# Kernel tuning notes

Hardware: AMD Instinct MI355X
Metric: run time of the kernel (lower is better)

## Reference

```python
import math
import jax
import jax.numpy as jnp
from jax import lax

D_MODEL = 1024
BATCH = 16
SEQ = 256
DEPTH = 2
DEC_BATCH = 2
DEC_SEQ = 1024
PAST_LEN = 256

GRID_W = 64
N_EVEN = (DEPTH + 1) // 2
N_ODD = DEPTH // 2

ATTN_HEADS = 8
ATTN_KV_HEADS = 2
HEAD_DIM = 64
ROPE_THETA = 10000.0
Q_BLOCK = 128
ATTN_Q_DIM = ATTN_HEADS * HEAD_DIM
ATTN_KV_DIM = ATTN_KV_HEADS * HEAD_DIM

SSD_HEADS = 8
SSD_HEAD_DIM = 64
SSD_D_INNER = SSD_HEADS * SSD_HEAD_DIM
SSD_GROUPS = 2
SSD_STATE = 64
SSD_CONV_K = 5
SSD_CHUNK = 128
SSD_CONV_DIM = SSD_D_INNER + 2 * SSD_GROUPS * SSD_STATE

AB_IN_DIM = ATTN_Q_DIM + 2 * ATTN_KV_DIM + SSD_D_INNER + SSD_CONV_DIM + 2 * SSD_HEADS
AB_SPLITS = (ATTN_Q_DIM, ATTN_Q_DIM + ATTN_KV_DIM, ATTN_Q_DIM + 2 * ATTN_KV_DIM,
             ATTN_Q_DIM + 2 * ATTN_KV_DIM + SSD_D_INNER,
             ATTN_Q_DIM + 2 * ATTN_KV_DIM + SSD_D_INNER + SSD_CONV_DIM)
AB_MIX_DIM = ATTN_Q_DIM + SSD_D_INNER

RWKV_HEAD_DIM = 64
RWKV_HEADS = D_MODEL // RWKV_HEAD_DIM
R_DECAY = 64
R_AAA = 64
R_GATE = 128

FFN_DIM = (((8 * D_MODEL + 2) // 3 + 255) // 256) * 256

RMS_EPS = 1e-6
GN_EPS = 64e-5
L2_EPS = 1e-12
F32 = jnp.float32


def rmsnorm(x, g, eps=RMS_EPS):
    xf = x.astype(F32)
    y = xf * lax.rsqrt(jnp.mean(xf * xf, axis=-1, keepdims=True) + eps)
    return (y * g.astype(F32)).astype(x.dtype)


def ada_params(cvec, w, b):
    m = jnp.einsum('...d,de->...e', jax.nn.silu(cvec), w) + b
    return jnp.split(m[..., None, :], 6, axis=-1)


def modulate(h, shift, scale):
    return h * (1 + scale) + shift


def swiglu(h, w_gate, w_up, w_down):
    hid = jax.nn.silu(jnp.einsum('btd,df->btf', h, w_gate)) * jnp.einsum('btd,df->btf', h, w_up)
    return jnp.einsum('btf,fd->btd', hid, w_down)


def grid_rope(n_tokens):
    rows = n_tokens // GRID_W
    row = jnp.repeat(jnp.arange(rows, dtype=F32), GRID_W)
    col = jnp.tile(jnp.arange(GRID_W, dtype=F32), rows)
    n_freq = HEAD_DIM // 4
    inv_freq = ROPE_THETA ** (-jnp.arange(n_freq, dtype=F32) / n_freq)
    ang = jnp.concatenate([row[:, None] * inv_freq, col[:, None] * inv_freq], axis=-1)
    return jnp.cos(ang), jnp.sin(ang)


def apply_rope(x, cos, sin):
    xf = x.astype(F32)
    x1, x2 = jnp.split(xf, 2, axis=-1)
    c = cos[None, :, None, :]
    s = sin[None, :, None, :]
    return jnp.concatenate([x1 * c - x2 * s, x1 * s + x2 * c], axis=-1).astype(x.dtype)


def block_attention(q, k, v):
    b, n, nh, d = q.shape
    kvh = k.shape[2]
    grp = nh // kvh
    nb = n // Q_BLOCK
    qb = jnp.moveaxis(q.reshape(b, nb, Q_BLOCK, kvh, grp, d), 1, 0)
    scale = d ** -0.5

    def one_block(qblk):
        s = jnp.einsum('bqkgd,bskd->bkgqs', qblk, k).astype(F32) * scale
        p = jax.nn.softmax(s, axis=-1).astype(v.dtype)
        return jnp.einsum('bkgqs,bskd->bqkgd', p, v)

    o = lax.map(one_block, qb)
    return jnp.moveaxis(o, 0, 1).reshape(b, n, nh * d)


def centred_dwconv(x, w, b):
    pad = SSD_CONV_K // 2
    n = x.shape[1]
    xp = jnp.pad(x, ((0, 0), (pad, pad), (0, 0)))
    y = b
    for i in range(SSD_CONV_K):
        y = y + xp[:, i:i + n] * w[i]
    return y


def ssd_chunked(x, dt, A, bm, cm, h0):
    b, n, nh, hp = x.shape
    ng, ns = bm.shape[2], bm.shape[3]
    L = SSD_CHUNK
    nc = n // L
    bh = jnp.repeat(bm.astype(F32), nh // ng, axis=2).reshape(b, nc, L, nh, ns)
    ch = jnp.repeat(cm.astype(F32), nh // ng, axis=2).reshape(b, nc, L, nh, ns)
    xdt = (x.astype(F32) * dt[..., None]).reshape(b, nc, L, nh, hp)
    a_cs = jnp.cumsum((dt * A).reshape(b, nc, L, nh), axis=2)
    lower = jnp.tril(jnp.ones((L, L), dtype=bool))[None, None, :, :, None]
    seg = jnp.exp(jnp.where(lower, a_cs[:, :, :, None, :] - a_cs[:, :, None, :, :], -jnp.inf))
    scores = jnp.einsum('bclhn,bcshn->bclsh', ch, bh) * seg
    y_diag = jnp.einsum('bclsh,bcshp->bclhp', scores, xdt)
    decay_end = jnp.exp(a_cs[:, :, -1:, :] - a_cs)
    chunk_states = jnp.einsum('bclhn,bclhp->bchpn', bh * decay_end[..., None], xdt)
    chunk_decay = jnp.exp(a_cs[:, :, -1, :])

    def carry_step(h, inp):
        st, dec = inp
        return h * dec[:, :, None, None] + st, h

    h_final, h_in = lax.scan(carry_step, h0.astype(F32),
                             (jnp.moveaxis(chunk_states, 1, 0), jnp.moveaxis(chunk_decay, 1, 0)))
    h_in = jnp.moveaxis(h_in, 0, 1)
    y_off = jnp.einsum('bclhn,bchpn->bclhp', ch * jnp.exp(a_cs)[..., None], h_in)
    return (y_diag + y_off).reshape(b, n, nh, hp), h_final


def mixer_ab(h, w_in, w_out, q_g, k_g, conv_w, conv_b, dt_bias, a_log, d_skip, ssd_g,
             rope, ctx_k, ctx_v, h0_f, h0_b):
    b, n, _ = h.shape
    proj = jnp.einsum('btd,de->bte', h, w_in)
    q, k, v, z, xbc, dt = jnp.split(proj, AB_SPLITS, axis=-1)
    q = rmsnorm(q.reshape(b, n, ATTN_HEADS, HEAD_DIM), q_g)
    k = rmsnorm(k.reshape(b, n, ATTN_KV_HEADS, HEAD_DIM), k_g)
    v = v.reshape(b, n, ATTN_KV_HEADS, HEAD_DIM)
    if rope is not None:
        q = apply_rope(q, rope[0], rope[1])
        k = apply_rope(k, rope[0], rope[1])
    if ctx_k is None:
        keys, vals = k, v
    else:
        keys = jnp.concatenate([ctx_k.astype(k.dtype), k], axis=1)
        vals = jnp.concatenate([ctx_v.astype(v.dtype), v], axis=1)
    attn = block_attention(q, keys, vals)
    xbc = jax.nn.silu(centred_dwconv(xbc, conv_w, conv_b))
    xs, bm, cm = jnp.split(xbc, [SSD_D_INNER, SSD_D_INNER + SSD_GROUPS * SSD_STATE], axis=-1)
    xs = xs.reshape(b, n, SSD_HEADS, SSD_HEAD_DIM)
    bm = bm.reshape(b, n, SSD_GROUPS, SSD_STATE)
    cm = cm.reshape(b, n, SSD_GROUPS, SSD_STATE)
    dt = jax.nn.softplus(dt.astype(F32).reshape(b, n, 2, SSD_HEADS) + dt_bias.astype(F32))
    A = -jnp.exp(a_log.astype(F32))
    y_f, hf = ssd_chunked(xs, dt[:, :, 0], A[0], bm, cm, h0_f)
    y_b, hb = ssd_chunked(xs[:, ::-1], dt[:, ::-1, 1], A[1], bm[:, ::-1], cm[:, ::-1], h0_b)
    y = y_f + y_b[:, ::-1] + d_skip.astype(F32)[:, None] * xs.astype(F32)
    y = rmsnorm(y.reshape(b, n, SSD_D_INNER) * jax.nn.silu(z.astype(F32)), ssd_g).astype(h.dtype)
    out = jnp.einsum('bte,ed->btd', jnp.concatenate([attn.astype(h.dtype), y], axis=-1), w_out)
    return out, k, v, hf, hb


def centred_shift(x):
    prev = jnp.pad(x, ((0, 0), (1, 0), (0, 0)))[:, :-1]
    nxt = jnp.pad(x, ((0, 0), (0, 1), (0, 0)))[:, 1:]
    return prev - x, nxt - x


def split_heads(t):
    return t.reshape(t.shape[:-1] + (RWKV_HEADS, RWKV_HEAD_DIM))


def rwkv7_scan(r, w, k, v, kk, a, s0):
    def step(S, inp):
        r_t, w_t, k_t, v_t, kk_t, a_t = inp
        sa = jnp.einsum('bhvk,bhk->bhv', S, kk_t)
        S = (S * w_t[:, :, None, :] - sa[..., None] * (kk_t * a_t)[:, :, None, :]
             + v_t[..., None] * k_t[:, :, None, :])
        return S, jnp.einsum('bhvk,bhk->bhv', S, r_t)

    xs = tuple(jnp.moveaxis(t, 1, 0) for t in (r, w, k, v, kk, a))
    s_final, y = lax.scan(step, s0.astype(F32), xs)
    return jnp.moveaxis(y, 0, 1), s_final


def mixer_rwkv(h, mu, w_r, w_k, w_v, w0, w1, w2, a0, a1, a2, g1, g2, k_k, k_a, r_k, ln_g, ln_b, w_o,
               s0_f, s0_b):
    b, n, _ = h.shape
    dp, dn = centred_shift(h)
    xmix = h[:, :, None, :] + dp[:, :, None, :] * mu[0] + dn[:, :, None, :] * mu[1]
    xr, xw, xk, xv, xa, xg = (xmix[:, :, i] for i in range(6))
    r = jnp.einsum('btd,de->bte', xr, w_r).astype(F32)
    k = jnp.einsum('btd,de->bte', xk, w_k).astype(F32)
    v = jnp.einsum('btd,de->bte', xv, w_v).astype(F32)
    wl = w0[:, None, None, :] + jnp.einsum('jbtr,jrd->jbtd', jnp.tanh(jnp.einsum('btd,jdr->jbtr', xw, w1)), w2)
    decay = jnp.exp(-jnp.exp(-jax.nn.softplus(-wl.astype(F32)) - 0.5))
    a = jax.nn.sigmoid((a0[:, None, None, :]
                        + jnp.einsum('jbtr,jrd->jbtd', jnp.einsum('btd,jdr->jbtr', xa, a1), a2)).astype(F32))
    g = jnp.einsum('btr,rd->btd', jax.nn.sigmoid(jnp.einsum('btd,dr->btr', xg, g1)), g2).astype(F32)
    kk = split_heads(k * k_k.astype(F32))
    kk = kk * lax.rsqrt(jnp.sum(kk * kk, axis=-1, keepdims=True) + L2_EPS)
    k_dir = split_heads(k[None] * (1 + (a - 1) * k_a.astype(F32)))
    rh, vh, a_h, w_h = split_heads(r), split_heads(v), split_heads(a), split_heads(decay)
    y_f, s_f = rwkv7_scan(rh, w_h[0], k_dir[0], vh, kk, a_h[0], s0_f)
    y_b, s_b = rwkv7_scan(rh[:, ::-1], w_h[1][:, ::-1], k_dir[1][:, ::-1], vh[:, ::-1], kk[:, ::-1],
                          a_h[1][:, ::-1], s0_b)
    y = y_f + y_b[:, ::-1]
    mean = jnp.mean(y, axis=-1, keepdims=True)
    var = jnp.mean(jnp.square(y - mean), axis=-1, keepdims=True)
# ... rest of the reference not shown
```

## Files before the change

kernel.hip:

```cpp
#include <hip/hip_runtime.h>
#include <cstdio>
#include <cstdint>

#ifndef MK_N_LAUNCHES
#define MK_N_LAUNCHES 1
#endif

#define LAS __attribute__((address_space(3)))
#define GAS __attribute__((address_space(1)))
typedef _Float16 h16;
typedef _Float16 h16x2 __attribute__((ext_vector_type(2)));
typedef _Float16 h16x4 __attribute__((ext_vector_type(4)));
typedef _Float16 h16x8 __attribute__((ext_vector_type(8)));
typedef float f32x4 __attribute__((ext_vector_type(4)));
typedef float f32x2 __attribute__((ext_vector_type(2)));
typedef unsigned u32x4 __attribute__((ext_vector_type(4)));

constexpr int D = 1024, NTOK = 6144, NCTX = 4096, FF = 2816;
constexpr int PROJ_LD = 2176;
constexpr int NPH = 21;
constexpr int NWAVES = 8, NTHREADS = 512;

constexpr size_t MiB = 1u << 20;
constexpr size_t WS_CTL = 0, CTL_ZERO_BYTES = 32768;
constexpr size_t WS_WIN = 1 * MiB;
constexpr size_t WS_WOUT = 6 * MiB;
constexpr size_t WS_WGU = 8 * MiB;
constexpr size_t WS_WDN = 30 * MiB;
constexpr size_t WS_WRKV = 41 * MiB;
constexpr size_t WS_WO = 48 * MiB;
constexpr size_t WS_W2T = 50 * MiB;
constexpr size_t WS_A2T = WS_W2T + 262144;
constexpr size_t WS_G2T = WS_A2T + 262144;
constexpr size_t WS_ADA = 51 * MiB;
constexpr size_t WS_ROPE = WS_ADA + 262144;
constexpr size_t WS_ROWSS = WS_ADA + 524288;
constexpr size_t WS_FBIAS = WS_ADA + 589824;
constexpr size_t WS_X = 52 * MiB;
constexpr size_t WS_HA = 76 * MiB;
constexpr size_t WS_HID = 88 * MiB;
constexpr size_t WS_PROJ = 121 * MiB;
constexpr size_t WS_Q16 = 172 * MiB;
constexpr size_t WS_K16C = 178 * MiB;
constexpr size_t WS_VT16C = 179 * MiB;
constexpr size_t WS_K16L = 180 * MiB;
constexpr size_t WS_VT16L = 181 * MiB;
constexpr size_t WS_CAT = 182 * MiB;
constexpr size_t WS_XBC = 194 * MiB;
constexpr size_t WS_DT = 212 * MiB;
constexpr size_t WS_DA = WS_DT + 6144 * 16 * 4;
constexpr size_t WS_SSDY = 213 * MiB;
constexpr size_t WS_G16 = 1 * MiB;
constexpr size_t WS_BONUS = 13 * MiB;
constexpr size_t WS_LORA16 = 76 * MiB;
constexpr size_t WS_R16 = 88 * MiB;
constexpr size_t WS_K16 = 100 * MiB;
constexpr size_t WS_Y16 = 88 * MiB;
constexpr size_t WS_V16 = 112 * MiB;
constexpr size_t WS_XMIX = 124 * MiB;
constexpr size_t WS_DEC16 = 124 * MiB;
constexpr size_t WS_A16 = 148 * MiB;
constexpr size_t WS_OPS2 = 172 * MiB;
constexpr size_t OPS2_ITEM = 6400;
constexpr size_t WS_END = 256 * MiB;

constexpr size_t O_Y = 0, O_K = 6291456, O_V = 6815744, O_SSDF = 7340032, O_SSDB = 7864320, O_RWF = 8388608, O_RWB = 9437184;

constexpr int LDS_BYTES = 148480;
constexpr int LDS_MISC = 147456;

struct Params {
    const float* in[46];
    float* out;
    unsigned char* ws;
    int ph_lo, ph_hi;
};
enum { I_XP = 0, I_XS, I_CK, I_CV, I_SSDF, I_SSDB, I_RWF, I_RWB, I_C, I_CCTX, I_MODW, I_MODB, I_NMG, I_NFG, I_WG, I_WU, I_WD,
       I_WIN, I_WOUT, I_QG, I_KG, I_CONVW, I_CONVB, I_DTB, I_ALOG, I_SSDD, I_SSDG, I_MU, I_WR, I_WK, I_WV, I_W0, I_W1, I_W2,
       I_A0, I_A1, I_A2, I_G1, I_G2, I_KKW, I_KA, I_RK, I_LNG, I_LNB, I_WO, I_FNG };

struct Ctx { int tid, lane, wave, bid, G; LAS unsigned char* lds; };

__device__ __forceinline__ float wave_sum(float v) {
#pragma unroll
    for (int o = 1; o < 64; o <<= 1) v += __shfl_xor(v, o);
    return v;
}
__device__ __forceinline__ float sigmoid_f(float x) { return __builtin_amdgcn_rcpf(1.f + __expf(-x)); }
__device__ __forceinline__ float silu_f(float x) { return x * sigmoid_f(x); }
__device__ __forceinline__ float softplus_f(float x) { return fmaxf(x, 0.f) + log1pf(__expf(-fabsf(x))); }
__device__ __forceinline__ int stream_of(int row) { return row < NCTX ? 0 : 1 + ((row - NCTX) >> 10); }
__device__ __forceinline__ h16x4 cvt4(f32x4 v) { h16x4 o; o.x = (h16)v.x; o.y = (h16)v.y; o.z = (h16)v.z; o.w = (h16)v.w; return o; }

template <int M> __device__ __forceinline__ void fmac_bc(float& d, float a, float b) {
    asm("v_fmac_f32_dpp %0, %1, %2 row_newbcast:%3 row_mask:0xf bank_mask:0xf" : "+v"(d) : "v"(a), "v"(b), "n"(M));
}
template <int M> __device__ __forceinline__ void fmac_bc_safe(float& d, float a, float b) {
    asm volatile("s_nop 1\n\tv_fmac_f32_dpp %0, %1, %2 row_newbcast:%3 row_mask:0xf bank_mask:0xf\n\ts_nop 1" : "+v"(d) : "v"(a), "v"(b), "n"(M));
}
template <int M> __device__ __forceinline__ void mul_bc(float& d, float a) {
    asm("v_mul_f32_dpp %0, %1, %0 row_newbcast:%2 row_mask:0xf bank_mask:0xf" : "+v"(d) : "v"(a), "n"(M));
}
__device__ __forceinline__ float rowsum4(float x) {
    float a = x, b = x;
    asm volatile("s_nop 1\n\tv_permlane16_swap_b32 %0, %1\n\ts_nop 1" : "+v"(a), "+v"(b));
    x = a + b; a = x; b = x;
    asm volatile("s_nop 1\n\tv_permlane32_swap_b32 %0, %1\n\ts_nop 1" : "+v"(a), "+v"(b));
    return a + b;
}

#define XB_TMO      128
#define XB_XCNT(j)  (256  + 64 * (j))
#define XB_XSUB(j)  (1280 + 64 * (j))
#define XB_XGEN(j)  (2304 + 64 * (j))
#define XB_TOP      3328
#define XB_TOPGEN   3392
#define XCD_BAR_WORDS 3456
#define XB_SPIN_CAP (1u << 22)
__device__ __forceinline__ unsigned xb_ld(unsigned* p)              { return __hip_atomic_load(p, __ATOMIC_RELAXED, __HIP_MEMORY_SCOPE_AGENT); }
__device__ __forceinline__ unsigned xb_add(unsigned* p, unsigned v) { return __hip_atomic_fetch_add(p, v, __ATOMIC_RELAXED, __HIP_MEMORY_SCOPE_AGENT); }
__device__ __forceinline__ unsigned xb_xcc_id() { return (unsigned)__builtin_amdgcn_s_getreg((3 << 11) | 20) & 0xFu; }
#define XB_SPIN(cond, bar) do { unsigned _sp = 0; while (cond) { __builtin_amdgcn_s_sleep(1); \
    if ((++_sp & 255u) == 0u) { if (xb_ld(&(bar)[XB_TMO])) break; if (_sp > XB_SPIN_CAP) { atomicAdd(&(bar)[XB_TMO], 1u); break; } } } } while (0)
struct XcdBarrier { unsigned* bar; unsigned x; volatile LAS unsigned* st; };
__device__ __forceinline__ XcdBarrier xcd_barrier_post(unsigned* bar, volatile LAS unsigned* st) {
    XcdBarrier b; b.bar = bar; b.x = xb_xcc_id(); b.st = st;
    if (threadIdx.x == 0) (void)xb_add(&bar[XB_XCNT(b.x)], 1u);
    return b;
}
__device__ __forceinline__ void xcd_barrier_complete(unsigned* bar, unsigned x, unsigned& nloc, unsigned& nx) {
    const unsigned G = gridDim.x * gridDim.y * gridDim.z;
    unsigned sum, cnt, mine, sp = 0u;
    for (;;) {
        sum = 0u; cnt = 0u; mine = 0u;
#pragma unroll
        for (unsigned j = 0; j < 16; ++j) { const unsigned c = xb_ld(&bar[XB_XCNT(j)]); sum += c; cnt += (c > 0u) ? 1u : 0u; mine = (j == x) ? c : mine; }
        if (sum == G) break;
        __builtin_amdgcn_s_sleep(1);
        if ((++sp & 255u) == 0u) { if (xb_ld(&bar[XB_TMO])) break; if (sp > XB_SPIN_CAP) { atomicAdd(&bar[XB_TMO], 1u); break; } }
    }
    nloc = mine > 0u ? mine : 1u; nx = cnt > 0u ? cnt : 1u;
}
__device__ __forceinline__ void xcd_barrier(const XcdBarrier& b) {
    asm volatile("s_waitcnt vmcnt(0)" ::: "memory");
    __syncthreads();
    if (threadIdx.x == 0) {
        unsigned* bar = b.bar;
        __builtin_amdgcn_s_waitcnt(0);
        unsigned nloc = b.st[0], nx = b.st[1];
        if (nloc == 0u) { xcd_barrier_complete(bar, b.x, nloc, nx); b.st[0] = nloc; b.st[1] = nx; }
        const unsigned old = xb_add(&bar[XB_XSUB(b.x)], 1u);
        const unsigned gen = old / nloc;
        if (old + 1u == (gen + 1u) * nloc) {
            __builtin_amdgcn_fence(__ATOMIC_RELEASE, "agent");
            asm volatile("s_waitcnt vmcnt(0)" ::: "memory");
            const unsigned og = xb_add(&bar[XB_TOP], 1u);
            const unsigned tg = og / nx;
            if (og + 1u == (tg + 1u) * nx) xb_add(&bar[XB_TOPGEN], 1u);
            else XB_SPIN(xb_ld(&bar[XB_TOPGEN]) == tg, bar);
            __builtin_amdgcn_fence(__ATOMIC_ACQUIRE, "agent");
            xb_add(&bar[XB_XGEN(b.x)], 1u);
            asm volatile("s_waitcnt vmcnt(0)" ::: "memory");
        } else {
            XB_SPIN(xb_ld(&bar[XB_XGEN(b.x)]) == gen, bar);
            __builtin_amdgcn_fence(__ATOMIC_ACQUIRE, "agent");
            asm volatile("s_waitcnt vmcnt(0)" ::: "memory");
        }
    }
    __syncthreads();
}

struct GemmTile { const h16* A; int lda; const h16* Bt; int ldb; int K; int m0, n0; };
constexpr int GEMM_STAGE_BYTES = 49152;

template <int BM>
__device__ __forceinline__ void gemm_tile(const Ctx& c, const GemmTile& g, f32x4 (&acc)[BM / 64][4]) {
    constexpr int MF = BM / 64, WM = BM / 4;
    LAS unsigned char* lds = c.lds;
    const int tid = c.tid, lane = c.lane, wave = c.wave;
    const int wm = wave >> 1, wn = wave & 1;
    const bool h1 = wave >= 4;
    const int srow = tid >> 3, schunk = (tid & 7) ^ (srow & 7);
    const h16* gA = g.A + (size_t)(g.m0 + srow) * g.lda + schunk * 8;
    const h16* gB = g.Bt + (size_t)(g.n0 + srow) * g.ldb + schunk * 8;
    const size_t stepA = (size_t)64 * g.lda, stepB = (size_t)64 * g.ldb;
    const unsigned ldsw = (unsigned)wave * 1024u;
    const int fr = lane & 15, fq = lane >> 4;
    int offA[2], offB[2];
#pragma unroll
    for (int s = 0; s < 2; ++s) {
        offA[s] = (wm * WM + fr) * 128 + (((s * 4 + fq) ^ (fr & 7)) << 4);
        offB[s] = 32768 + (wn * 64 + fr) * 128 + (((s * 4 + fq) ^ (fr & 7)) << 4);
    }
#pragma unroll
    for (int i = 0; i < MF; ++i)
#pragma unroll
        for (int j = 0; j < 4; ++j) acc[i][j] = (f32x4){0.f, 0.f, 0.f, 0.f};
    const int nk = g.K >> 6;
#define G_LDSA(kt, buf, p_) __builtin_amdgcn_global_load_lds((const unsigned*)(gA + (p_) * stepA + (size_t)(kt) * 64), (LAS unsigned*)(lds + (buf) * GEMM_STAGE_BYTES + (p_) * 8192 + ldsw), 16, 0, 0)
#define G_LDSB(kt, buf, p_) __builtin_amdgcn_global_load_lds((const unsigned*)(gB + (p_) * stepB + (size_t)(kt) * 64), (LAS unsigned*)(lds + (buf) * GEMM_STAGE_BYTES + 32768 + (p_) * 8192 + ldsw), 16, 0, 0)
#define G_PART0(kt, buf) do { G_LDSA(kt, buf, 0); G_LDSA(kt, buf, 1); G_LDSA(kt, buf, 2); } while (0)
#define G_PART1(kt, buf) do { if (MF == 4) G_LDSA(kt, buf, 3); G_LDSB(kt, buf, 0); G_LDSB(kt, buf, 1); } while (0)
#define G_BAR() do { asm volatile("s_waitcnt lgkmcnt(0)" ::: "memory"); __builtin_amdgcn_s_barrier(); asm volatile("" ::: "memory"); } while (0)
    G_PART0(0, 0); G_PART1(0, 0);
    if (nk > 1) { G_PART0(1, 1); G_PART1(1, 1); if (MF == 4) asm volatile("s_waitcnt vmcnt(6)" ::: "memory"); else asm volatile("s_waitcnt vmcnt(5)" ::: "memory"); }
    else asm volatile("s_waitcnt vmcnt(0)" ::: "memory");
    G_BAR();
    if (h1) G_BAR();
    int cur = 0;
    for (int kt = 0; kt < nk; ++kt) {
        const int nb = cur >= 1 ? cur - 1 : 2;
        const LAS unsigned char* lb = lds + cur * GEMM_STAGE_BYTES;
        const bool more = kt + 2 < nk;
        h16x8 af[MF], bf[4];
        if (more) G_PART0(kt + 2, nb);
#pragma unroll
        for (int i = 0; i < MF; ++i) af[i] = *(const LAS h16x8*)(lb + offA[0] + i * 2048);
#pragma unroll
        for (int j = 0; j < 4; ++j) bf[j] = *(const LAS h16x8*)(lb + offB[0] + j * 2048);
        G_BAR();
        __builtin_amdgcn_s_setprio(1);
#pragma unroll
        for (int i = 0; i < MF; ++i)
#pragma unroll
            for (int j = 0; j < 4; ++j) acc[i][j] = __builtin_amdgcn_mfma_f32_16x16x32_f16(bf[j], af[i], acc[i][j], 0, 0, 0);
        __builtin_amdgcn_s_setprio(0);
        G_BAR();
        if (kt + 1 < nk) { if (more) asm volatile("s_waitcnt vmcnt(3)" ::: "memory"); else asm volatile("s_waitcnt vmcnt(0)" ::: "memory"); }
        if (more) G_PART1(kt + 2, nb);
#pragma unroll
        for (int i = 0; i < MF; ++i) af[i] = *(const LAS h16x8*)(lb + offA[1] + i * 2048);
#pragma unroll
        for (int j = 0; j < 4; ++j) bf[j] = *(const LAS h16x8*)(lb + offB[1] + j * 2048);
        G_BAR();
        __builtin_amdgcn_s_setprio(1);
#pragma unroll
        for (int i = 0; i < MF; ++i)
#pragma unroll
            for (int j = 0; j < 4; ++j) acc[i][j] = __builtin_amdgcn_mfma_f32_16x16x32_f16(bf[j], af[i], acc[i][j], 0, 0, 0);
        __builtin_amdgcn_s_setprio(0);
        G_BAR();
        cur = cur == 2 ? 0 : cur + 1;
    }
    if (!h1) G_BAR();
#undef G_LDSA
#undef G_LDSB
#undef G_PART0
#undef G_PART1
#undef G_BAR
}

__device__ __forceinline__ void tr_item(const float* W, int ldw, int nvalid, int k0, int n0, h16* dst, int ldd, int drow0, LAS float* scr, int lane) {
    const int c4 = lane & 7, kr = lane >> 3;
    const bool ok = (n0 + 4 * c4) < nvalid;
#pragma unroll
    for (int i = 0; i < 8; ++i) {
        const int kk = kr + 8 * i;
        const f32x4 v = ok ? *(const f32x4*)(W + (size_t)(k0 + kk) * ldw + n0 + 4 * c4) : (f32x4){0.f, 0.f, 0.f, 0.f};
        LAS float* s = scr + kk * 33 + 4 * c4;
        s[0] = v[0]; s[1] = v[1]; s[2] = v[2]; s[3] = v[3];
    }
    asm volatile("s_waitcnt lgkmcnt(0)" ::: "memory");
    const int cch = lane & 7;
#pragma unroll
    for (int j = 0; j < 4; ++j) {
        const int n = (lane >> 3) + 8 * j; const LAS float* s = scr + (8 * cch) * 33 + n;
        h16x8 o;
#pragma unroll
        for (int e = 0; e < 8; ++e) o[e] = (h16)s[e * 33];
        *(h16x8*)(dst + (size_t)(drow0 + n) * ldd + k0 + 8 * cch) = o;
    }
    asm volatile("s_waitcnt lgkmcnt(0)" ::: "memory");
}
struct TrJob { const float* src; int K, N, ldw, nvalid; h16* dst; int ldd, kind, base; };
__device__ __forceinline__ int tr_job(const Params& p, int j, TrJob& J) {
    unsigned char* ws = p.ws;
    switch (j) {
    case 0: J = {p.in[I_WIN], 1024, 2176, 2064, 2064, (h16*)(ws + WS_WIN), 1024, 0, 0}; break;
    case 1: J = {p.in[I_WOUT], 1024, 1024, 1024, 1024, (h16*)(ws + WS_WOUT), 1024, 0, 0}; break;
    case 2: case 3: J = {p.in[I_WG] + (size_t)(j - 2) * 1024 * 2816, 1024, 2816, 2816, 2816, (h16*)(ws + WS_WGU) + (size_t)(j - 2) * 5632 * 1024, 1024, 1, 0}; break;
    case 4: case 5: J = {p.in[I_WU] + (size_t)(j - 4) * 1024 * 2816, 1024, 2816, 2816, 2816, (h16*)(ws + WS_WGU) + (size_t)(j - 4) * 5632 * 1024, 1024, 2, 0}; break;
    case 6: case 7: J = {p.in[I_WD] + (size_t)(j - 6) * 2816 * 1024, 2816, 1024, 1024, 1024, (h16*)(ws + WS_WDN) + (size_t)(j - 6) * 1024 * 2816, 2816, 0, 0}; break;
    case 8: J = {p.in[I_WR], 1024, 1024, 1024, 1024, (h16*)(ws + WS_WRKV), 1024, 0, 0}; break;
    case 9: J = {p.in[I_WK], 1024, 1024, 1024, 1024, (h16*)(ws + WS_WRKV), 1024, 0, 1024}; break;
    case 10: J = {p.in[I_WV], 1024, 1024, 1024, 1024, (h16*)(ws + WS_WRKV), 1024, 0, 2048}; break;
    case 11: case 12: J = {p.in[I_W1] + (size_t)(j - 11) * 1024 * 64, 1024, 64, 64, 64, (h16*)(ws + WS_WRKV), 1024, 0, 3072 + 64 * (j - 11)}; break;
    case 13: case 14: J = {p.in[I_A1] + (size_t)(j - 13) * 1024 * 64, 1024, 64, 64, 64, (h16*)(ws + WS_WRKV), 1024, 0, 3072 + 128 + 64 * (j - 13)}; break;
    case 15: J = {p.in[I_G1], 1024, 128, 128, 128, (h16*)(ws + WS_WRKV), 1024, 0, 3072 + 256}; break;
    case 16: J = {p.in[I_WO], 1024, 1024, 1024, 1024, (h16*)(ws + WS_WO), 1024, 0, 0}; break;
    case 17: case 18: J = {p.in[I_W2] + (size_t)(j - 17) * 64 * 1024, 64, 1024, 1024, 1024, (h16*)(ws + WS_W2T) + (size_t)(j - 17) * 1024 * 64, 64, 0, 0}; break;
    case 19: case 20: J = {p.in[I_A2] + (size_t)(j - 19) * 64 * 1024, 64, 1024, 1024, 1024, (h16*)(ws + WS_A2T) + (size_t)(j - 19) * 1024 * 64, 64, 0, 0}; break;
    default: J = {p.in[I_G2], 128, 1024, 1024, 1024, (h16*)(ws + WS_G2T), 128, 0, 0}; break;
    }
    return (J.K / 64) * (J.N / 32);
}
constexpr int N_TRJOBS = 22;

__device__ __forceinline__ void ada_unit(const Params& p, const Ctx& c, int u) {
    LAS float* sc = (LAS float*)c.lds;
    LAS float* red = (LAS float*)(c.lds + 16384);
    const int layer = u / 96, cb = u % 96;
    __syncthreads();
    for (int i = c.tid; i < 3072; i += NTHREADS) {
        const int k = i >> 10, d = i & 1023;
        const float v = (k == 0) ? p.in[I_CCTX][d] : p.in[I_C][(k - 1) * 1024 + d];
        sc[i] = silu_f(v);
    }
    __syncthreads();
    const int tx = c.tid & 15, dg = c.tid >> 4;
    const float* w = p.in[I_MODW] + (size_t)layer * 1024 * 6144 + (size_t)(dg * 32) * 6144 + cb * 64 + tx * 4;
    f32x4 a0 = {0, 0, 0, 0}, a1 = a0, a2 = a0;
#pragma unroll 8
    for (int d = 0; d < 32; ++d) {
        const f32x4 wv = *(const f32x4*)(w + (size_t)d * 6144);
        const int dd = dg * 32 + d;
        a0 += wv * sc[dd]; a1 += wv * sc[1024 + dd]; a2 += wv * sc[2048 + dd];
    }
    *(LAS f32x4*)(red + (dg * 3 + 0) * 64 + tx * 4) = a0;
    *(LAS f32x4*)(red + (dg * 3 + 1) * 64 + tx * 4) = a1;
    *(LAS f32x4*)(red + (dg * 3 + 2) * 64 + tx * 4) = a2;
    __syncthreads();
    if (c.tid < 192) {
        const int k = c.tid >> 6, col = c.tid & 63;
        float s = p.in[I_MODB][layer * 6144 + cb * 64 + col];
#pragma unroll 8
        for (int g = 0; g < 32; ++g) s += red[(g * 3 + k) * 64 + col];
        ((float*)(p.ws + WS_ADA))[(layer * 3 + k) * 6144 + cb * 64 + col] = s;
    }
}

constexpr int N_CONV_ITEMS = 11392, N_CONV_UNITS = N_CONV_ITEMS / 64;
__device__ __forceinline__ void conv_unit(const Params& p, const Ctx& c, int u) {
    LAS float* scr = (LAS float*)(c.lds + c.wave * 16384);
    __syncthreads();
    for (int e = 0; e < 8; ++e) {
        int it = u * 64 + c.wave * 8 + e;
        int j = 1; TrJob J; int cnt = tr_job(p, j, J);
        while (it >= cnt) { it -= cnt; ++j; cnt = tr_job(p, j, J); }
        const int nblk = J.N / 32, kb = it / nblk, nb = it % nblk, n0 = nb * 32;
        const int drow0 = J.kind == 0 ? J.base + n0 : (J.kind == 1 ? 2 * n0 : 2 * n0 + 32);
        tr_item(J.src, J.ldw, J.nvalid, kb * 64, n0, J.dst, J.ldd, drow0, scr, c.lane);
    }
    __syncthreads();
}
__device__ __forceinline__ void phase0(const Params& p, const Ctx& c) {
    for (int u = c.bid; u < 192; u += c.G) ada_unit(p, c, u);
    __syncthreads();
    {
        LAS float* scr = (LAS float*)(c.lds + c.wave * 16384);
        const int gw = c.bid * NWAVES + c.wave, NGW = c.G * NWAVES;
        TrJob J; const int cnt = tr_job(p, 0, J);
        const int nblk = J.N / 32;
        for (int it = gw; it < cnt; it += NGW) {
            const int kb = it / nblk, nb = it % nblk, n0 = nb * 32;
            tr_item(J.src, J.ldw, J.nvalid, kb * 64, n0, J.dst, J.ldd, J.base + n0, scr, c.lane);
        }
    }
    { float* rs_ = (float*)(p.ws + WS_ROWSS); for (int i = c.bid * NTHREADS + c.tid; i < 2 * NTOK; i += c.G * NTHREADS) rs_[i] = 0.f; }
    const int gt = c.bid * NTHREADS + c.tid, NGT = c.G * NTHREADS;
    float* rc = (float*)(p.ws + WS_ROPE); float* rs = rc + 32768;
    for (int i = gt; i < 32768; i += NGT) {
        const int tok = i >> 5, f = i & 31;
        const float pos = (float)((f < 16) ? (tok >> 6) : (tok & 63));
        const float inv = powf(10000.f, -(float)(f & 15) / 16.f);
        const float ang = pos * inv;
        rc[i] = cosf(ang); rs[i] = sinf(ang);
    }
    h16* k16l = (h16*)(p.ws + WS_K16L); h16* vt16l = (h16*)(p.ws + WS_VT16L);
    for (int i = gt; i < 65536; i += NGT) {
        const int d = i & 63, kvh = (i >> 6) & 1, key = (i >> 7) & 255, b = i >> 15;
        k16l[((size_t)(b * 2 + kvh) * 1280 + key) * 64 + d] = (h16)p.in[I_CK][i];
        vt16l[((size_t)(b * 2 + kvh) * 64 + d) * 1280 + key] = (h16)p.in[I_CV][i];
    }
}

__device__ __forceinline__ void load_row(const float* r, int lane, f32x4 (&v)[4]) {
#pragma unroll
    for (int j = 0; j < 4; ++j) v[j] = *(const f32x4*)(r + 256 * j + 4 * lane);
}
__device__ __forceinline__ float row_rstd(const f32x4 (&v)[4]) {
    float s = 0.f;
#pragma unroll
    for (int j = 0; j < 4; ++j) s += v[j].x * v[j].x + v[j].y * v[j].y + v[j].z * v[j].z + v[j].w * v[j].w;
    return rsqrtf(wave_sum(s) * (1.f / 1024.f) + 1e-6f);
}
__device__ __forceinline__ const float* xin_row(const Params& p, int row) {
    return row < NCTX ? p.in[I_XP] + (size_t)row * D : p.in[I_XS] + (size_t)(row - NCTX) * D;
}
__device__ __forceinline__ void phase_normmod(const Params& p, const Ctx& c, bool from_input, const float* g, int layer, int ch_sh, int ch_sc) {
    const int gw = c.bid * NWAVES + c.wave, NGW = c.G * NWAVES;
    const float* ada = (const float*)(p.ws + WS_ADA);
    h16* hA = (h16*)(p.ws + WS_HA);
    for (int row = gw; row < NTOK; row += NGW) {
        const float* xr = from_input ? xin_row(p, row) : (const float*)(p.ws + WS_X) + (size_t)row * D;
        f32x4 v[4]; load_row(xr, c.lane, v);
        const float rstd = row_rstd(v);
        const float* a = ada + (size_t)(layer * 3 + stream_of(row)) * 6144;
#pragma unroll
        for (int j = 0; j < 4; ++j) {
            const int col = 256 * j + 4 * c.lane;
            const f32x4 gg = *(const f32x4*)(g + col), sh = *(const f32x4*)(a + ch_sh * 1024 + col), sc = *(const f32x4*)(a + ch_sc * 1024 + col);
            const f32x4 o = v[j] * rstd * gg * (sc + 1.f) + sh;
            *(h16x4*)(hA + (size_t)row * D + col) = cvt4(o);
        }
    }
}

__device__ __forceinline__ void phase_postproj(const Params& p, const Ctx& c) {
    const int gw = c.bid * NWAVES + c.wave, NGW = c.G * NWAVES, lane = c.lane;
    const float* proj = (const float*)(p.ws + WS_PROJ);
    float* xbc = (float*)(p.ws + WS_XBC);
    float* dtv = (float*)(p.ws + WS_DT);
    for (int it = gw; it < 384 * 3; it += NGW) {
        const int seg = it / 3, cb = it % 3, row0 = seg * 16, ch = cb * 256 + lane * 4;
        const int T = row0 >= NCTX ? 1024 : 256, t0 = (row0 >= NCTX ? row0 - NCTX : row0) & (T - 1);
        f32x4 x[20];
#pragma unroll
        for (int r = 0; r < 20; ++r) {
            const int tt = t0 + r - 2;
            x[r] = (tt >= 0 && tt < T) ? *(const f32x4*)(proj + (size_t)(row0 + r - 2) * PROJ_LD + 1280 + ch) : (f32x4){0.f, 0.f, 0.f, 0.f};
        }
        f32x4 w[5];
#pragma unroll
        for (int i = 0; i < 5; ++i) w[i] = *(const f32x4*)(p.in[I_CONVW] + i * 768 + ch);
        const f32x4 bias = *(const f32x4*)(p.in[I_CONVB] + ch);
#pragma unroll
        for (int r = 0; r < 16; ++r) {
            f32x4 a = bias;
#pragma unroll
            for (int i = 0; i < 5; ++i) a += w[i] * x[r + i];
            f32x4 o; o[0] = silu_f(a[0]); o[1] = silu_f(a[1]); o[2] = silu_f(a[2]); o[3] = silu_f(a[3]);
            *(f32x4*)(xbc + (size_t)(row0 + r) * 768 + ch) = o;
        }
    }
    for (int it = gw; it < NTOK / 4; it += NGW) {
        const int row = it * 4 + (lane >> 4), e = lane & 15;
        dtv[row * 16 + e] = softplus_f(proj[(size_t)row * PROJ_LD + 2048 + e] + p.in[I_DTB][e]);
    }
}

__device__ __forceinline__ void phase_ssdcombine(const Params& p, const Ctx& c) {
    const int gw = c.bid * NWAVES + c.wave, NGW = c.G * NWAVES, lane = c.lane;
    {
        const float* ada = (const float*)(p.ws + WS_ADA); float* fb = (float*)(p.ws + WS_FBIAS);
        for (int it = gw; it < 2 * 5632; it += NGW) {
            const int l = it / 5632, n = it % 5632;
            const h16* wr = (const h16*)(p.ws + WS_WGU) + ((size_t)l * 5632 + n) * 1024 + lane * 16;
            const h16x8 w0 = *(const h16x8*)wr, w1 = *(const h16x8*)(wr + 8);
            float a0 = 0.f, a1 = 0.f, a2 = 0.f;
#pragma unroll
            for (int e = 0; e < 16; ++e) {
                const float w = (float)(e < 8 ? w0[e & 7] : w1[e & 7]); const int k = lane * 16 + e;
                a0 += w * ada[(size_t)(l * 3 + 0) * 6144 + 3072 + k]; a1 += w * ada[(size_t)(l * 3 + 1) * 6144 + 3072 + k]; a2 += w * ada[(size_t)(l * 3 + 2) * 6144 + 3072 + k];
            }
            a0 = wave_sum(a0); a1 = wave_sum(a1); a2 = wave_sum(a2);
            if (lane == 0) { fb[(size_t)(l * 3 + 0) * 5632 + n] = a0; fb[(size_t)(l * 3 + 1) * 5632 + n] = a1; fb[(size_t)(l * 3 + 2) * 5632 + n] = a2; }
        }
    }
    const float* ssdy = (const float*)(p.ws + WS_SSDY);
    const float* xbc = (const float*)(p.ws + WS_XBC);
    const float* proj = (const float*)(p.ws + WS_PROJ);
    h16* cat = (h16*)(p.ws + WS_CAT);
    for (int row = gw; row < NTOK; row += NGW) {
        const int c0 = lane * 8, h = lane >> 3;
        const float dsk = p.in[I_SSDD][h];
        float y[8]; float ss = 0.f;
#pragma unroll
        for (int e = 0; e < 2; ++e) {
            const f32x4 yf = *(const f32x4*)(ssdy + (size_t)row * 512 + c0 + 4 * e), yb = *(const f32x4*)(ssdy + (size_t)(NTOK + row) * 512 + c0 + 4 * e);
            const f32x4 xs = *(const f32x4*)(xbc + (size_t)row * 768 + c0 + 4 * e), z = *(const f32x4*)(proj + (size_t)row * PROJ_LD + 768 + c0 + 4 * e);
#pragma unroll
            for (int q = 0; q < 4; ++q) { const float v = (yf[q] + yb[q] + dsk * xs[q]) * silu_f(z[q]); y[4 * e + q] = v; ss += v * v; }
        }
        const float rstd = rsqrtf(wave_sum(ss) * (1.f / 512.f) + 1e-6f);
        h16x8 o;
#pragma unroll
        for (int e = 0; e < 8; ++e) o[e] = (h16)(y[e] * rstd * p.in[I_SSDG][c0 + e]);
        *(h16x8*)(cat + (size_t)row * D + 512 + c0) = o;
    }
}

__device__ __forceinline__ void phase_rwkvmix(const Params& p, const Ctx& c) {
    const int gw = c.bid * NWAVES + c.wave, NGW = c.G * NWAVES, lane = c.lane;
    const float* X = (const float*)(p.ws + WS_X);
    const float* ada = (const float*)(p.ws + WS_ADA);
    const float* g = p.in[I_NMG] + 1024;
    h16* xm = (h16*)(p.ws + WS_XMIX);
    for (int row = gw; row < NTOK; row += NGW) {
        const bool lat = row >= NCTX;
        const int r2 = lat ? row - NCTX : row;
        const int t = lat ? (r2 & 1023) : (r2 & 255), T = lat ? 1024 : 256;
        const float* a = ada + (size_t)(3 + stream_of(row)) * 6144;
        f32x4 h0[4], hp[4], hn[4];
        load_row(X + (size_t)row * D, lane, h0);
        const float r0 = row_rstd(h0);
        const bool hasp = t > 0, hasn = t < T - 1;
        float rp = 0.f, rn = 0.f;
        if (hasp) { load_row(X + (size_t)(row - 1) * D, lane, hp); rp = row_rstd(hp); }
        if (hasn) { load_row(X + (size_t)(row + 1) * D, lane, hn); rn = row_rstd(hn); }
#pragma unroll
        for (int j = 0; j < 4; ++j) {
            const int col = 256 * j + 4 * lane;
            const f32x4 gg = *(const f32x4*)(g + col), sh = *(const f32x4*)(a + col), sc = *(const f32x4*)(a + 1024 + col);
            const f32x4 m = gg * (sc + 1.f);
            const f32x4 hh = h0[j] * r0 * m + sh;
            f32x4 dp = -hh, dn = -hh;
            if (hasp) dp = (hp[j] * rp * m + sh) - hh;
            if (hasn) dn = (hn[j] * rn * m + sh) - hh;
#pragma unroll
            for (int i = 0; i < 6; ++i) {
                const f32x4 m0 = *(const f32x4*)(p.in[I_MU] + i * 1024 + col), m1 = *(const f32x4*)(p.in[I_MU] + (6 + i) * 1024 + col);
                *(h16x4*)(xm + ((size_t)i * NTOK + row) * D + col) = cvt4(hh + dp * m0 + dn * m1);
            }
        }
    }
}

template <int N> __device__ __forceinline__ float dpp_row_shr1(float x) {
    return __builtin_bit_cast(float, __builtin_amdgcn_update_dpp(0x3f800000, __builtin_bit_cast(int, x), 0x110 + N, 0xf, 0xf, false));
}
__device__ __forceinline__ float dpp_bcast15(float x) {
    return __builtin_bit_cast(float, __builtin_amdgcn_update_dpp(0, __builtin_bit_cast(int, x), 0x150 + 15, 0xf, 0xf, false));
}
template <int J> struct TriSolve {
    static __device__ __forceinline__ void run(float (&Tm)[4], const float (&nL)[16]) {
#pragma unroll
        for (int cc = 0; cc < 4; ++cc) { float src_ = Tm[cc]; fmac_bc_safe<J>(Tm[cc], src_, nL[J]); }
        if constexpr (J < 14) TriSolve<J + 1>::run(Tm, nL);
    }
};
__device__ __forceinline__ void phase_rwkvprep(const Params& p, const Ctx& c) {
    const int gw = c.bid * NWAVES + c.wave, NGW = c.G * NWAVES, lane = c.lane;
    const int i = lane & 15, g = lane >> 4;
    LAS unsigned char* scr = c.lds + c.wave * 8192;
    const h16* r16 = (const h16*)(p.ws + WS_R16); const h16* k16 = (const h16*)(p.ws + WS_K16);
    float* bonus = (float*)(p.ws + WS_BONUS);
    for (int item = gw; item < 2 * 384 * 16; item += NGW) {
        const int h = item & 15, rbg = (item >> 4) % 384, dir = item / (16 * 384);
        const int row0 = rbg * 16, row = row0 + (dir ? 15 - i : i);
        h16* dec = (h16*)(p.ws + WS_DEC16) + (size_t)dir * NTOK * D; h16* a16 = (h16*)(p.ws + WS_A16) + (size_t)dir * NTOK * D;
        float kv[16], rv[16], wv[16], av[16];
#pragma unroll
        for (int q = 0; q < 4; ++q) {
            const size_t o = (size_t)row * D + h * 64 + 16 * q + 4 * g;
            const h16x4 k4 = *(const h16x4*)(k16 + o), r4 = *(const h16x4*)(r16 + o), d4 = *(const h16x4*)(dec + o), a4 = *(const h16x4*)(a16 + o);
#pragma unroll
            for (int jj = 0; jj < 4; ++jj) { kv[4 * q + jj] = (float)k4[jj]; rv[4 * q + jj] = (float)r4[jj]; wv[4 * q + jj] = 1.f - (float)d4[jj]; av[4 * q + jj] = (float)a4[jj]; }
        }
        float kap[16], ss = 0.f;
#pragma unroll
        for (int q = 0; q < 4; ++q) {
            const f32x4 kkw = *(const f32x4*)(p.in[I_KKW] + h * 64 + 16 * q + 4 * g);
// ... 748 lines not shown
```

Measured before the change: 1.052 ms.

## Simplify GEMM pipeline to one barrier per k-tile, dropping ping-pong wave staggering

Replaces the staggered ping-pong schedule in the GEMM tile loop with a plain triple-buffered loop. The old schedule offset two wave halves, split each k-tile into two half-steps, used four barriers per tile and raised priority around the MFMA bursts. The new loop waits for the current stage, takes one barrier, issues the next prefetch, then runs both k-halves back to back. This cuts barrier count and scheduling complexity, at the risk of losing the overlap between one half's LDS reads and the other half's MFMAs.

```diff
diff --git a/kernel.hip b/kernel.hip
--- a/kernel.hip
+++ b/kernel.hip
@@ -179,7 +179,6 @@
     LAS unsigned char* lds = c.lds;
     const int tid = c.tid, lane = c.lane, wave = c.wave;
     const int wm = wave >> 1, wn = wave & 1;
-    const bool h1 = wave >= 4;
     const int srow = tid >> 3, schunk = (tid & 7) ^ (srow & 7);
     const h16* gA = g.A + (size_t)(g.m0 + srow) * g.lda + schunk * 8;
     const h16* gB = g.Bt + (size_t)(g.n0 + srow) * g.ldb + schunk * 8;
@@ -197,57 +196,41 @@
 #pragma unroll
         for (int j = 0; j < 4; ++j) acc[i][j] = (f32x4){0.f, 0.f, 0.f, 0.f};
     const int nk = g.K >> 6;
-#define G_LDSA(kt, buf, p_) __builtin_amdgcn_global_load_lds((const unsigned*)(gA + (p_) * stepA + (size_t)(kt) * 64), (LAS unsigned*)(lds + (buf) * GEMM_STAGE_BYTES + (p_) * 8192 + ldsw), 16, 0, 0)
-#define G_LDSB(kt, buf, p_) __builtin_amdgcn_global_load_lds((const unsigned*)(gB + (p_) * stepB + (size_t)(kt) * 64), (LAS unsigned*)(lds + (buf) * GEMM_STAGE_BYTES + 32768 + (p_) * 8192 + ldsw), 16, 0, 0)
-#define G_PART0(kt, buf) do { G_LDSA(kt, buf, 0); G_LDSA(kt, buf, 1); G_LDSA(kt, buf, 2); } while (0)
-#define G_PART1(kt, buf) do { if (MF == 4) G_LDSA(kt, buf, 3); G_LDSB(kt, buf, 0); G_LDSB(kt, buf, 1); } while (0)
-#define G_BAR() do { asm volatile("s_waitcnt lgkmcnt(0)" ::: "memory"); __builtin_amdgcn_s_barrier(); asm volatile("" ::: "memory"); } while (0)
-    G_PART0(0, 0); G_PART1(0, 0);
-    if (nk > 1) { G_PART0(1, 1); G_PART1(1, 1); if (MF == 4) asm volatile("s_waitcnt vmcnt(6)" ::: "memory"); else asm volatile("s_waitcnt vmcnt(5)" ::: "memory"); }
-    else asm volatile("s_waitcnt vmcnt(0)" ::: "memory");
-    G_BAR();
-    if (h1) G_BAR();
+#define GEMM_STAGE(kt, buf) do { \
+        _Pragma("unroll") for (int _p = 0; _p < MF; ++_p) \
+            __builtin_amdgcn_global_load_lds((const unsigned*)(gA + _p * stepA + (size_t)(kt) * 64), (LAS unsigned*)(lds + (buf) * GEMM_STAGE_BYTES + _p * 8192 + ldsw), 16, 0, 0); \
+        _Pragma("unroll") for (int _p = 0; _p < 2; ++_p) \
+            __builtin_amdgcn_global_load_lds((const unsigned*)(gB + _p * stepB + (size_t)(kt) * 64), (LAS unsigned*)(lds + (buf) * GEMM_STAGE_BYTES + 32768 + _p * 8192 + ldsw), 16, 0, 0); \
+    } while (0)
+    GEMM_STAGE(0, 0);
+    if (nk > 1) GEMM_STAGE(1, 1);
     int cur = 0;
     for (int kt = 0; kt < nk; ++kt) {
-        const int nb = cur >= 1 ? cur - 1 : 2;
+        if (kt + 1 < nk) { if (MF == 4) asm volatile("s_waitcnt vmcnt(6)" ::: "memory"); else asm volatile("s_waitcnt vmcnt(5)" ::: "memory"); }
+        else asm volatile("s_waitcnt vmcnt(0)" ::: "memory");
+        asm volatile("s_waitcnt lgkmcnt(0)" ::: "memory");
+        __builtin_amdgcn_s_barrier();
+        asm volatile("" ::: "memory");
+        if (kt + 2 < nk) { const int nb = cur >= 1 ? cur - 1 : 2; GEMM_STAGE(kt + 2, nb); }
         const LAS unsigned char* lb = lds + cur * GEMM_STAGE_BYTES;
-        const bool more = kt + 2 < nk;
-        h16x8 af[MF], bf[4];
-        if (more) G_PART0(kt + 2, nb);
-#pragma unroll
-        for (int i = 0; i < MF; ++i) af[i] = *(const LAS h16x8*)(lb + offA[0] + i * 2048);
-#pragma unroll
-        for (int j = 0; j < 4; ++j) bf[j] = *(const LAS h16x8*)(lb + offB[0] + j * 2048);
-        G_BAR();
-        __builtin_amdgcn_s_setprio(1);
-#pragma unroll
-        for (int i = 0; i < MF; ++i)
-#pragma unroll
-            for (int j = 0; j < 4; ++j) acc[i][j] = __builtin_amdgcn_mfma_f32_16x16x32_f16(bf[j], af[i], acc[i][j], 0, 0, 0);
-        __builtin_amdgcn_s_setprio(0);
-        G_BAR();
-        if (kt + 1 < nk) { if (more) asm volatile("s_waitcnt vmcnt(3)" ::: "memory"); else asm volatile("s_waitcnt vmcnt(0)" ::: "memory"); }
-        if (more) G_PART1(kt + 2, nb);
-#pragma unroll
-        for (int i = 0; i < MF; ++i) af[i] = *(const LAS h16x8*)(lb + offA[1] + i * 2048);
-#pragma unroll
-        for (int j = 0; j < 4; ++j) bf[j] = *(const LAS h16x8*)(lb + offB[1] + j * 2048);
-        G_BAR();
-        __builtin_amdgcn_s_setprio(1);
-#pragma unroll
-        for (int i = 0; i < MF; ++i)
-#pragma unroll
-            for (int j = 0; j < 4; ++j) acc[i][j] = __builtin_amdgcn_mfma_f32_16x16x32_f16(bf[j], af[i], acc[i][j], 0, 0, 0);
-        __builtin_amdgcn_s_setprio(0);
-        G_BAR();
+#pragma unroll
+        for (int s = 0; s < 2; ++s) {
+            h16x8 af[MF], bf[4];
+#pragma unroll
+            for (int i = 0; i < MF; ++i) af[i] = *(const LAS h16x8*)(lb + offA[s] + i * 2048);
+#pragma unroll
+            for (int j = 0; j < 4; ++j) bf[j] = *(const LAS h16x8*)(lb + offB[s] + j * 2048);
+#pragma unroll
+            for (int i = 0; i < MF; ++i)
+#pragma unroll
+                for (int j = 0; j < 4; ++j) acc[i][j] = __builtin_amdgcn_mfma_f32_16x16x32_f16(bf[j], af[i], acc[i][j], 0, 0, 0);
+        }
         cur = cur == 2 ? 0 : cur + 1;
     }
-    if (!h1) G_BAR();
-#undef G_LDSA
-#undef G_LDSB
-#undef G_PART0
-#undef G_PART1
-#undef G_BAR
+    asm volatile("s_waitcnt lgkmcnt(0)" ::: "memory");
+    __builtin_amdgcn_s_barrier();
+    asm volatile("" ::: "memory");
+#undef GEMM_STAGE
 }
 
 __device__ __forceinline__ void tr_item(const float* W, int ldw, int nvalid, int k0, int n0, h16* dst, int ldd, int drow0, LAS float* scr, int lane) {
```

Measured after the change: 1.040 ms. Within noise of the previous version (-1.1%).
